# Optimization experiments

Hardware: AMD Instinct MI355X
Metric: run time of the kernel (lower is better)

The kernel has to match this reference:

```python
"""Hybrid autoregressive decoder trunk (DEPTH identical layers).

Per layer:
  h = RMSNorm(x)
  one combined input projection of h, columns partitioned into
    [MLA q-latent | MLA kv-latent | MLA shared rope key | HGRN2 q | HGRN2 forget | HGRN2 input | HGRN2 output gate | gate_A | gate_B]
  branch A: multi-head latent attention (low-rank q and kv, decoupled rotary key), causal softmax attention
  branch B: HGRN2 gated linear recurrence with state expansion (chunkwise), grouped RMSNorm and swish output gate
  merged = sigmoid(gate_A) * P_A(A) + sigmoid(gate_B) * P_B(B);  x = x + W_o merged
  x = x + W_down( silu(g) * u ),  [g, u] = causal depthwise conv3( W_up RMSNorm(x) )
Final RMSNorm.

Inputs: x (BATCH, SEQ, D_MODEL) float32, positions (BATCH, SEQ) int32, per-layer weights stacked on a leading DEPTH axis.
Output: (BATCH, SEQ, D_MODEL).
"""
import jax, jax.numpy as jnp
from jax import lax
import numpy as np

D_MODEL = 2048
BATCH = 1
SEQ = 8192
DEPTH = 4

MLA_HEADS = D_MODEL // 128
Q_LORA = 512
KV_LORA = 512
NOPE_DIM = 128
ROPE_DIM = 64
V_DIM = 128
ROPE_THETA = 10000.0
Q_BLOCK = 128
MASK_VALUE = -1e30
HGRN_HEADS = D_MODEL // 128
HGRN_DK = 128
HGRN_DV = 128
HGRN_K = HGRN_HEADS * HGRN_DK
HGRN_V = HGRN_HEADS * HGRN_DV
CHUNK = 64
MIN_FORGET = 1e-30
D_FF = ((8 * D_MODEL // 3 + 255) // 256) * 256
CONV_WIDTH = 3
EPS = 1e-6
IN_SPLITS = (Q_LORA, KV_LORA, ROPE_DIM, HGRN_K, HGRN_K, HGRN_V, HGRN_V, D_MODEL, D_MODEL)
IN_WIDTH = sum(IN_SPLITS)


def rmsnorm(x, g):
    xf = x.astype(jnp.float32)
    y = xf * lax.rsqrt(jnp.mean(xf * xf, axis=-1, keepdims=True) + EPS)
    return (y * g.astype(jnp.float32)).astype(x.dtype)


def rope_tables(positions):
    inv_freq = ROPE_THETA ** (-jnp.arange(0, ROPE_DIM, 2, dtype=jnp.float32) / ROPE_DIM)
    ang = positions.astype(jnp.float32)[..., None] * inv_freq
    return jnp.cos(ang)[:, :, None, :], jnp.sin(ang)[:, :, None, :]


def apply_rope(x, cos, sin):
    xf = x.astype(jnp.float32)
    x1, x2 = jnp.split(xf, 2, axis=-1)
    return jnp.concatenate([x1 * cos - x2 * sin, x2 * cos + x1 * sin], axis=-1).astype(x.dtype)


def causal_block_attention(q, k, v):
    B, S, H, Dqk = q.shape
    nb = S // Q_BLOCK
    scale = Dqk ** -0.5
    qb = q.reshape(B, nb, Q_BLOCK, H, Dqk).transpose(1, 0, 2, 3, 4)
    key_pos = jnp.arange(S)

    def one_block(args):
        q_blk, blk = args
        s = jnp.einsum('bqhd,bkhd->bhqk', q_blk, k).astype(jnp.float32) * scale
        q_pos = blk * Q_BLOCK + jnp.arange(Q_BLOCK)
        s = jnp.where(key_pos[None, :] <= q_pos[:, None], s, MASK_VALUE)
        p = jax.nn.softmax(s, axis=-1).astype(v.dtype)
        return jnp.einsum('bhqk,bkhd->bqhd', p, v)

    out = lax.map(one_block, (qb, jnp.arange(nb)))
    return out.transpose(1, 0, 2, 3, 4).reshape(B, S, H, v.shape[-1])


def hgrn2_chunkwise(q, k, log_f, v):
    B, S, H, DK = q.shape
    DV = v.shape[-1]
    nc = S // CHUNK

    def to_chunks(t):
        return t.astype(jnp.float32).reshape(B, nc, CHUNK, H, t.shape[-1]).transpose(1, 0, 3, 2, 4)

    qc, kc, gc, vc = to_chunks(q), to_chunks(k), to_chunks(log_f), to_chunks(v)
    causal = jnp.tril(jnp.ones((CHUNK, CHUNK), dtype=bool))[:, :, None]

    def step(state, inp):
        q_, k_, g_, v_ = inp
        b = jnp.cumsum(g_, axis=-2)
        diff = b[..., :, None, :] - b[..., None, :, :]
        decay = jnp.where(causal, jnp.exp(jnp.where(causal, diff, 0.0)), 0.0)
        scores = jnp.einsum('bhtd,bhsd,bhtsd->bhts', q_, k_, decay)
        o_intra = jnp.einsum('bhts,bhsv->bhtv', scores, v_)
        o_inter = jnp.einsum('bhtd,bhdv->bhtv', q_ * jnp.exp(b), state)
        b_last = b[..., -1:, :]
        k_dec = k_ * jnp.exp(b_last - b)
        new_state = state * jnp.exp(b_last[..., 0, :])[..., None] + jnp.einsum('bhsd,bhsv->bhdv', k_dec, v_)
        return new_state, o_intra + o_inter

    state0 = jnp.zeros((B, H, DK, DV), jnp.float32)
    _, out = lax.scan(step, state0, (qc, kc, gc, vc))
    return out.transpose(1, 0, 3, 2, 4).reshape(B, S, H, DV)


def causal_dwconv(u, w, b):
    S = u.shape[1]
    up = jnp.pad(u, ((0, 0), (CONV_WIDTH - 1, 0), (0, 0)))
    y = b
    for j in range(CONV_WIDTH):
        y = y + w[j] * up[:, j:j + S, :]
    return y


def setup_inputs(seed: int = 0) -> dict:
    key = jax.random.key(seed)
    ks = jax.random.split(key, 24)
    f32 = jnp.float32

    def nrm(k, shape, scale):
        return jax.random.normal(k, shape, f32) * scale

    def gain(k, shape):
        return 1.0 + 0.02 * jax.random.normal(k, shape, f32)

    res_scale = (2.0 * DEPTH) ** -0.5
    x = jax.random.normal(ks[0], (BATCH, SEQ, D_MODEL), f32)
    offsets = jax.random.randint(ks[1], (BATCH, 1), 0, 4096, dtype=jnp.int32)
    positions = offsets + jnp.arange(SEQ, dtype=jnp.int32)[None, :]
    return {
        "x": x,
        "positions": positions,
        "attn_norm_g": gain(ks[2], (DEPTH, D_MODEL)),
        "w_in": nrm(ks[3], (DEPTH, D_MODEL, IN_WIDTH), D_MODEL ** -0.5),
        "q_norm_g": gain(ks[4], (DEPTH, Q_LORA)),
        "w_uq": nrm(ks[5], (DEPTH, Q_LORA, MLA_HEADS * (NOPE_DIM + ROPE_DIM)), Q_LORA ** -0.5),
        "kv_norm_g": gain(ks[6], (DEPTH, KV_LORA)),
        "w_ukv": nrm(ks[7], (DEPTH, KV_LORA, MLA_HEADS * (NOPE_DIM + V_DIM)), KV_LORA ** -0.5),
        "hgrn_lb_logits": nrm(ks[8], (DEPTH, HGRN_K), 0.5),
        "hgrn_out_norm_g": gain(ks[9], (DEPTH, HGRN_DV)),
        "w_branch_a": nrm(ks[10], (DEPTH, MLA_HEADS * V_DIM, D_MODEL), (MLA_HEADS * V_DIM) ** -0.5),
        "w_branch_b": nrm(ks[11], (DEPTH, HGRN_V, D_MODEL), HGRN_V ** -0.5),
        "w_out": nrm(ks[12], (DEPTH, D_MODEL, D_MODEL), D_MODEL ** -0.5 * res_scale),
        "ffn_norm_g": gain(ks[13], (DEPTH, D_MODEL)),
        "w_up": nrm(ks[14], (DEPTH, D_MODEL, 2 * D_FF), D_MODEL ** -0.5),
        "conv_w": nrm(ks[15], (DEPTH, CONV_WIDTH, 2 * D_FF), CONV_WIDTH ** -0.5),
        "conv_b": nrm(ks[16], (DEPTH, 2 * D_FF), 0.01),
        "w_down": nrm(ks[17], (DEPTH, D_FF, D_MODEL), D_FF ** -0.5 * res_scale),
        "final_norm_g": gain(ks[18], (D_MODEL,)),
    }


def reference(x, positions, attn_norm_g, w_in, q_norm_g, w_uq, kv_norm_g, w_ukv, hgrn_lb_logits,
              hgrn_out_norm_g, w_branch_a, w_branch_b, w_out, ffn_norm_g, w_up, conv_w, conv_b,
              w_down, final_norm_g):
    B, S, _ = x.shape
    cos, sin = rope_tables(positions)
    p = jax.nn.softmax(hgrn_lb_logits.astype(jnp.float32), axis=0)
    lower_bounds = jnp.cumsum(p, axis=0) - p[0]
    split_points = [int(s) for s in np.cumsum(IN_SPLITS)[:-1]]

    for l in range(DEPTH):
        h = rmsnorm(x, attn_norm_g[l])
        proj = h @ w_in[l]
        c_q, c_kv, k_rope, hq, hf, hi, hg, gate_a, gate_b = jnp.split(proj, split_points, axis=-1)

        q = (rmsnorm(c_q, q_norm_g[l]) @ w_uq[l]).reshape(B, S, MLA_HEADS, NOPE_DIM + ROPE_DIM)
        kv = (rmsnorm(c_kv, kv_norm_g[l]) @ w_ukv[l]).reshape(B, S, MLA_HEADS, NOPE_DIM + V_DIM)
        q_nope, q_pe = q[..., :NOPE_DIM], q[..., NOPE_DIM:]
        k_nope, v = kv[..., :NOPE_DIM], kv[..., NOPE_DIM:]
        q_pe = apply_rope(q_pe, cos, sin)
        k_pe = jnp.broadcast_to(apply_rope(k_rope[:, :, None, :], cos, sin), (B, S, MLA_HEADS, ROPE_DIM))
        attn = causal_block_attention(jnp.concatenate([q_nope, q_pe], axis=-1),
                                      jnp.concatenate([k_nope, k_pe], axis=-1), v)
        attn = attn.reshape(B, S, MLA_HEADS * V_DIM)

        lb = lower_bounds[l]
        z = hf.astype(jnp.float32)
        forget = lb + (1.0 - lb) * jax.nn.sigmoid(z)
        log_f = jnp.log(jnp.maximum(forget, MIN_FORGET))
        k_in = 1.0 - forget
        rec = hgrn2_chunkwise(jax.nn.silu(hq).reshape(B, S, HGRN_HEADS, HGRN_DK),
                              k_in.reshape(B, S, HGRN_HEADS, HGRN_DK),
                              log_f.reshape(B, S, HGRN_HEADS, HGRN_DK),
                              hi.reshape(B, S, HGRN_HEADS, HGRN_DV)).astype(x.dtype)
        rec = rmsnorm(rec, hgrn_out_norm_g[l]) * jax.nn.silu(hg.reshape(B, S, HGRN_HEADS, HGRN_DV))
        rec = rec.reshape(B, S, HGRN_V)

        merged = (jax.nn.sigmoid(gate_a) * (attn @ w_branch_a[l])
                  + jax.nn.sigmoid(gate_b) * (rec @ w_branch_b[l]))
        x = x + merged @ w_out[l]

        h = rmsnorm(x, ffn_norm_g[l])
        u = causal_dwconv(h @ w_up[l], conv_w[l], conv_b[l])
        g, up = jnp.split(u, 2, axis=-1)
        x = x + (jax.nn.silu(g) * up) @ w_down[l]

    return rmsnorm(x, final_norm_g)
```

## Files before the change

### kernel.hip

```cpp
#include <hip/hip_runtime.h>
#include <cstdio>
#include <cstdint>
namespace pg8 {
#define PG8_LAS __attribute__((address_space(3)))
typedef unsigned short bf16_t;
typedef short bf16x8 __attribute__((ext_vector_type(8)));
typedef float f32x4 __attribute__((ext_vector_type(4)));
typedef unsigned u32x4 __attribute__((ext_vector_type(4)));
constexpr int BM = 256, BK = 64, HALF = 128, HTB = HALF * BK * 2  , STAGE_BYTES = 8 * HTB, NXCD = 8, WGM = 8;

__host__ __device__ __forceinline__ int lds_byte(int r, int c) { const int st = (r >> 4) * 2 + (c >> 5), rr = r & 15, cc = c & 31, ob = rr * 64 + cc * 2; return st * 1024 + (ob ^ (((ob >> 9) & 1) << 5)); }
__host__ __device__ __forceinline__ void stage_rc(int b, int& R, int& C) { const int st = b / 1024, sb = b % 1024, swz = sb ^ (((sb >> 9) & 1) << 5); R = (st >> 1) * 16 + swz / 64; C = (st & 1) * 32 + (swz % 64) / 2; }
__host__ __device__ __forceinline__ int perm32(int rho) { const int n = rho >> 4, i = rho & 15; return 8 * (i >> 2) + 4 * n + (i & 3); }

struct Unit { int pm, pn; };
struct Gemm { const bf16_t* A; const bf16_t* Bt; int M, N, K, lda, ldb; int mstep = BM; };

struct StaticOrder {
    int nM, nN, nwg, G, c;
    __host__ __device__ void init(int M, int N, int G_, int c_) { nM = M / BM; nN = N / BM; nwg = nM * nN; G = G_; c = c_; }
    __host__ __device__ bool next(int i, Unit& u) const {
        const long L = (long)i * G + c; if (L >= nwg) return false;
        int wgid = (int)L; { const int q = nwg / NXCD, r = nwg % NXCD, xcd = wgid % NXCD, off = wgid / NXCD; wgid = (xcd < r ? xcd * (q + 1) : r * (q + 1) + (xcd - r) * q) + off; }
        const int nig = WGM * nN, gid = wgid / nig, fm = gid * WGM, gsz = (nM - fm) < WGM ? (nM - fm) : WGM;
// ... 213 lines not shown
    b[2] = v1[2] * cs[3] - v1[3] * sn[3]; b[3] = v1[3] * cs[3] + v1[2] * sn[3];
    v0 = a; v1 = b;
}

struct EpiIn {
    static constexpr bool PERM = true, AFTER_DRAIN = false;
    unsigned char* ws;
    __device__ __forceinline__ void operator()(const f32x4 (&acc)[2][2][4][2], const Unit& u, int wr, int wc, int fr, int fq) const {
        const int pn = u.pn, row0 = u.pm * BM + wr * 64 + fr, lc = wc * 32 + 8 * fq;
        if (pn == 4) {
            if (wc < 2) {
                const float* COS = (const float*)(ws + WS_COS); const float* SIN = (const float*)(ws + WS_SIN); bf16_t* KPE = (bf16_t*)(ws + WS_KPE);
#pragma unroll
                for (int ai = 0; ai < 2; ++ai)
#pragma unroll
                    for (int m = 0; m < 4; ++m) { const int row = row0 + ai * HALF + m * 16;
                        f32x4 v0 = acc[ai][0][m][0], v1 = acc[ai][0][m][1];
                        const f32x4 cs = *(const f32x4*)(COS + (size_t)row * 32 + wc * 16 + 4 * fq), sn = *(const f32x4*)(SIN + (size_t)row * 32 + wc * 16 + 4 * fq);
                        rope8(v0, v1, cs, sn);
                        *(u32x4*)(KPE + (size_t)row * 64 + lc) = pack8(v0, v1);
                        if (m & 1) asm volatile("" ::: "memory"); }
            }
        } else if (pn >= 13 && pn < 21) {
            float* HF = (float*)(ws + WS_HF);
#pragma unroll
            for (int ai = 0; ai < 2; ++ai)
#pragma unroll
                for (int m = 0; m < 4; ++m) { float* rp = HF + (size_t)(row0 + ai * HALF + m * 16) * 2048 + (pn - 13) * 256 + lc;
#pragma unroll
                    for (int bj = 0; bj < 2; ++bj) { *(f32x4*)(rp + bj * HALF) = acc[ai][bj][m][0]; *(f32x4*)(rp + bj * HALF + 4) = acc[ai][bj][m][1]; } }
        } else {
            bf16_t* base; int ldc, act;
            if (pn < 4) { base = (bf16_t*)(ws + WS_CQKV) + pn * 256; ldc = 1024; act = 0; }
            else { const int gi = (pn < 13) ? 0 : ((pn - 13) >> 3), ct = (pn < 13) ? (pn - 5) : ((pn - 13) & 7);
                   base = (bf16_t*)(ws + WS_HQ + (size_t)gi * GSTRIDE) + ct * 256; ldc = 2048; act = (gi <= 1) ? 1 : 2; }
#pragma unroll
            for (int ai = 0; ai < 2; ++ai)
#pragma unroll
                for (int m = 0; m < 4; ++m) { bf16_t* rp = base + (size_t)(row0 + ai * HALF + m * 16) * ldc + lc;
#pragma unroll
                    for (int bj = 0; bj < 2; ++bj) { f32x4 v0 = acc[ai][bj][m][0], v1 = acc[ai][bj][m][1];
                        if (act == 1) { v0 = silu4(v0); v1 = silu4(v1); }
                        else if (act == 2) { v0 = sigm4(v0); v1 = sigm4(v1); }
                        *(u32x4*)(rp + bj * HALF) = pack8(v0, v1); } }
        }
    }
};
struct EpiStore {
    static constexpr bool PERM = true, AFTER_DRAIN = false;
    bf16_t* O; int ldc;
    __device__ __forceinline__ void operator()(const f32x4 (&acc)[2][2][4][2], const Unit& u, int wr, int wc, int fr, int fq) const {
        const int row0 = u.pm * BM + wr * 64 + fr, col0 = u.pn * BM + wc * 32 + 8 * fq;
#pragma unroll
// ... 17 lines not shown
                for (int m = 0; m < 4; ++m)
#pragma unroll
                    for (int bj = 0; bj < 2; ++bj) *(u32x4*)(base + (size_t)(row0 + ai * HALF + m * 16) * 2048 + bj * HALF) = pack8(acc[ai][bj][m][0] * QSCALE, acc[ai][bj][m][1] * QSCALE);
        } else {
            const float* COS = (const float*)(ws + WS_COS); const float* SIN = (const float*)(ws + WS_SIN);
            bf16_t* base = (bf16_t*)(ws + WS_QR) + (pn - 8) * 256 + lc; const int p0 = (wc & 1) * 16 + 4 * fq;
#pragma unroll
            for (int ai = 0; ai < 2; ++ai)
#pragma unroll
                for (int m = 0; m < 4; ++m) { const int row = row0 + ai * HALF + m * 16;
                    const f32x4 cs = *(const f32x4*)(COS + (size_t)row * 32 + p0), sn = *(const f32x4*)(SIN + (size_t)row * 32 + p0);
#pragma unroll
                    for (int bj = 0; bj < 2; ++bj) { f32x4 v0 = acc[ai][bj][m][0] * QSCALE, v1 = acc[ai][bj][m][1] * QSCALE; rope8(v0, v1, cs, sn);
                        *(u32x4*)(base + (size_t)row * 1024 + bj * HALF) = pack8(v0, v1); }
                    if (m & 1) asm volatile("" ::: "memory"); }
        }
    }
};
struct EpiGateA {
    static constexpr bool PERM = true, AFTER_DRAIN = false;
    unsigned char* ws;
    __device__ __forceinline__ void operator()(const f32x4 (&acc)[2][2][4][2], const Unit& u, int wr, int wc, int fr, int fq) const {
        const int row0 = u.pm * BM + wr * 64 + fr, col0 = u.pn * BM + wc * 32 + 8 * fq;
        const bf16_t* G = (const bf16_t*)(ws + WS_GA); float* M1 = (float*)(ws + WS_M1);
#pragma unroll
        for (int ai = 0; ai < 2; ++ai)
#pragma unroll
            for (int m = 0; m < 4; ++m) { const size_t off = (size_t)(row0 + ai * HALF + m * 16) * 2048 + col0;
#pragma unroll
                for (int bj = 0; bj < 2; ++bj) { const u32x4 g = *(const u32x4*)(G + off + bj * HALF);
                    const f32x4 g0 = {bflo(g.x), bfhi(g.x), bflo(g.y), bfhi(g.y)}, g1 = {bflo(g.z), bfhi(g.z), bflo(g.w), bfhi(g.w)};
                    *(f32x4*)(M1 + off + bj * HALF) = acc[ai][bj][m][0] * g0; *(f32x4*)(M1 + off + bj * HALF + 4) = acc[ai][bj][m][1] * g1; }
                if (m & 1) asm volatile("" ::: "memory"); }
    }
};
struct EpiGateB {
    static constexpr bool PERM = true, AFTER_DRAIN = false;
    unsigned char* ws;
    __device__ __forceinline__ void operator()(const f32x4 (&acc)[2][2][4][2], const Unit& u, int wr, int wc, int fr, int fq) const {
        const int row0 = u.pm * BM + wr * 64 + fr, col0 = u.pn * BM + wc * 32 + 8 * fq;
        const bf16_t* G = (const bf16_t*)(ws + WS_GB); const float* M1 = (const float*)(ws + WS_M1); bf16_t* O = (bf16_t*)(ws + WS_MRG);
#pragma unroll
        for (int ai = 0; ai < 2; ++ai)
#pragma unroll
            for (int m = 0; m < 4; ++m) { const size_t off = (size_t)(row0 + ai * HALF + m * 16) * 2048 + col0;
#pragma unroll
                for (int bj = 0; bj < 2; ++bj) { const u32x4 g = *(const u32x4*)(G + off + bj * HALF);
                    const f32x4 g0 = {bflo(g.x), bfhi(g.x), bflo(g.y), bfhi(g.y)}, g1 = {bflo(g.z), bfhi(g.z), bflo(g.w), bfhi(g.w)};
                    const f32x4 m0 = *(const f32x4*)(M1 + off + bj * HALF), m1 = *(const f32x4*)(M1 + off + bj * HALF + 4);
                    *(u32x4*)(O + off + bj * HALF) = pack8(m0 + acc[ai][bj][m][0] * g0, m1 + acc[ai][bj][m][1] * g1); }
                if (m & 1) asm volatile("" ::: "memory"); }
    }
};
struct EpiRes {
    static constexpr bool PERM = true, AFTER_DRAIN = false;
    float* X;
    __device__ __forceinline__ void operator()(const f32x4 (&acc)[2][2][4][2], const Unit& u, int wr, int wc, int fr, int fq) const {
        const int row0 = u.pm * BM + wr * 64 + fr, col0 = u.pn * BM + wc * 32 + 8 * fq;
#pragma unroll
        for (int ai = 0; ai < 2; ++ai)
#pragma unroll
            for (int m = 0; m < 4; ++m) { float* rp = X + (size_t)(row0 + ai * HALF + m * 16) * 2048 + col0;
#pragma unroll
                for (int bj = 0; bj < 2; ++bj) { const f32x4 a = *(const f32x4*)(rp + bj * HALF), b = *(const f32x4*)(rp + bj * HALF + 4);
                    *(f32x4*)(rp + bj * HALF) = a + acc[ai][bj][m][0]; *(f32x4*)(rp + bj * HALF + 4) = b + acc[ai][bj][m][1]; }
                if (m & 1) asm volatile("" ::: "memory"); }
    }
};

__device__ __forceinline__ float dpp_shr1(float fill, float v) { return __builtin_bit_cast(float, __builtin_amdgcn_update_dpp(__builtin_bit_cast(int, fill), __builtin_bit_cast(int, v), 0x111, 0xf, 0xf, false)); }
__device__ __forceinline__ float dpp_shr2(float fill, float v) { return __builtin_bit_cast(float, __builtin_amdgcn_update_dpp(__builtin_bit_cast(int, fill), __builtin_bit_cast(int, v), 0x112, 0xf, 0xf, false)); }
__device__ __forceinline__ float dpp_ror1(float v) { return __builtin_bit_cast(float, __builtin_amdgcn_update_dpp(0, __builtin_bit_cast(int, v), 0x121, 0xf, 0xf, false)); }
__device__ __forceinline__ float dpp_ror2(float v) { return __builtin_bit_cast(float, __builtin_amdgcn_update_dpp(0, __builtin_bit_cast(int, v), 0x122, 0xf, 0xf, false)); }
struct EpiConv {
    static constexpr bool PERM = true, AFTER_DRAIN = false;
    bf16_t* ACT; const float* cw; const float* cb; PG8_LAS float* EX;
    __device__ __forceinline__ void operator()(const f32x4 (&acc)[2][2][4][2], const Unit& u, int wr, int wc, int fr, int fq) const {
        const int lc = wc * 32 + 8 * fq;
        if (fr >= 14) {
#pragma unroll
            for (int ai = 0; ai < 2; ++ai)
#pragma unroll
                for (int bj = 0; bj < 2; ++bj)
#pragma unroll
                    for (int n = 0; n < 2; ++n) *(PG8_LAS f32x4*)(EX + ((2 * ai + wr) * 2 + (fr - 14)) * 256 + bj * HALF + lc + 4 * n) = acc[ai][bj][3][n];
        }
        asm volatile("s_waitcnt lgkmcnt(0)" ::: "memory"); __builtin_amdgcn_s_barrier(); asm volatile("" ::: "memory");
        const int ch0 = u.pn * HALF + lc;
        const int trow0 = u.pm * 254 - 2 + wr * 64 + fr;
#pragma unroll
        for (int n = 0; n < 2; ++n) {
            const int ch = ch0 + 4 * n;
            const f32x4 g0 = *(const f32x4*)(cw + ch), g1 = *(const f32x4*)(cw + DFF2 + ch), g2 = *(const f32x4*)(cw + 2 * DFF2 + ch), gb = *(const f32x4*)(cb + ch);
            const f32x4 u0 = *(const f32x4*)(cw + DFF + ch), u1 = *(const f32x4*)(cw + DFF2 + DFF + ch), u2 = *(const f32x4*)(cw + 2 * DFF2 + DFF + ch), ub = *(const f32x4*)(cb + DFF + ch);
#pragma unroll
            for (int ai = 0; ai < 2; ++ai) {
                const int b = 2 * ai + wr;
                f32x4 f1g = {0.f, 0.f, 0.f, 0.f}, f2g = f1g, f1u = f1g, f2u = f1g;
                if (b > 0) { const PG8_LAS float* e63 = EX + ((b - 1) * 2 + 1) * 256 + lc + 4 * n; const PG8_LAS float* e2 = EX + ((b - 1) * 2 + (fr == 0 ? 0 : 1)) * 256 + lc + 4 * n;
                    f1g = *(const PG8_LAS f32x4*)e63; f2g = *(const PG8_LAS f32x4*)e2; f1u = *(const PG8_LAS f32x4*)(e63 + HALF); f2u = *(const PG8_LAS f32x4*)(e2 + HALF); }
#pragma unroll
                for (int m = 0; m < 4; ++m) {
                    const f32x4 cg = acc[ai][0][m][n], cu = acc[ai][1][m][n];
                    if (m > 0) { const f32x4 pg = acc[ai][0][m - 1][n], pu = acc[ai][1][m - 1][n];
#pragma unroll
                        for (int i = 0; i < 4; ++i) { f1g[i] = dpp_ror1(pg[i]); f2g[i] = dpp_ror2(pg[i]); f1u[i] = dpp_ror1(pu[i]); f2u[i] = dpp_ror2(pu[i]); } }
                    f32x4 r;
#pragma unroll
                    for (int i = 0; i < 4; ++i) { const float G = gb[i] + g0[i] * dpp_shr2(f2g[i], cg[i]) + g1[i] * dpp_shr1(f1g[i], cg[i]) + g2[i] * cg[i];
                                                  const float U = ub[i] + u0[i] * dpp_shr2(f2u[i], cu[i]) + u1[i] * dpp_shr1(f1u[i], cu[i]) + u2[i] * cu[i];
                                                  r[i] = G * sigm(G) * U; }
                    const int t = trow0 + ai * HALF + m * 16;
                    if (t >= u.pm * 254 && t < S_) { v2u_t w; w.x = cvt_pk_bf16(r[0], r[1]); w.y = cvt_pk_bf16(r[2], r[3]); *(v2u_t*)(ACT + (size_t)t * DFF + ch) = w; }
                }
            }
        }
    }
// ... 175 lines not shown
            if (valid) {
                const bf16* kn = KN + (size_t)j * 2048 + h * 128; const bf16* kp = KPE + (size_t)j * 64;
#pragma unroll 4
                for (int c = 0; c < 24; ++c) { const v4u w = (c < 16) ? *(const v4u*)(kn + c * 8) : *(const v4u*)(kp + (c - 16) * 8); const LAS float* qq = qs + c * 8;
                    s += bflo(w.x) * qq[0] + bfhi(w.x) * qq[1] + bflo(w.y) * qq[2] + bfhi(w.y) * qq[3] + bflo(w.z) * qq[4] + bfhi(w.z) * qq[5] + bflo(w.w) * qq[6] + bfhi(w.w) * qq[7]; }
            } else s = -__builtin_inff();
            const float mn = fmaxf(m, wave_max(s)); const float alpha = __builtin_amdgcn_exp2f(m - mn); const float p = valid ? __builtin_amdgcn_exp2f(s - mn) : 0.f;
            l = l * alpha + wave_sum(p); m = mn; o0 *= alpha; o1 *= alpha;
#pragma unroll
            for (int c = 0; c < 8; ++c) { const v4u a = *(const v4u*)(v0p + j0 + c * 8), b = *(const v4u*)(v1p + j0 + c * 8);
                const float p0 = __builtin_bit_cast(float, __builtin_amdgcn_readlane(__builtin_bit_cast(int, p), c * 8 + 0)), p1 = __builtin_bit_cast(float, __builtin_amdgcn_readlane(__builtin_bit_cast(int, p), c * 8 + 1));
                const float p2 = __builtin_bit_cast(float, __builtin_amdgcn_readlane(__builtin_bit_cast(int, p), c * 8 + 2)), p3 = __builtin_bit_cast(float, __builtin_amdgcn_readlane(__builtin_bit_cast(int, p), c * 8 + 3));
                const float p4 = __builtin_bit_cast(float, __builtin_amdgcn_readlane(__builtin_bit_cast(int, p), c * 8 + 4)), p5 = __builtin_bit_cast(float, __builtin_amdgcn_readlane(__builtin_bit_cast(int, p), c * 8 + 5));
                const float p6 = __builtin_bit_cast(float, __builtin_amdgcn_readlane(__builtin_bit_cast(int, p), c * 8 + 6)), p7 = __builtin_bit_cast(float, __builtin_amdgcn_readlane(__builtin_bit_cast(int, p), c * 8 + 7));
                o0 += p0 * bflo(a.x) + p1 * bfhi(a.x) + p2 * bflo(a.y) + p3 * bfhi(a.y) + p4 * bflo(a.z) + p5 * bfhi(a.z) + p6 * bflo(a.w) + p7 * bfhi(a.w);
                o1 += p0 * bflo(b.x) + p1 * bfhi(b.x) + p2 * bflo(b.y) + p3 * bfhi(b.y) + p4 * bflo(b.z) + p5 * bfhi(b.z) + p6 * bflo(b.w) + p7 * bfhi(b.w); }
        }
        const float il = 1.f / l;
        *(unsigned*)(ATT + (size_t)q * 2048 + h * 128 + 2 * lane) = pk2(o0 * il, o1 * il);
        asm volatile("" ::: "memory");
    }
}
__device__ __forceinline__ void hgrn_naive(unsigned char* ws, int layer, int gw, int ngw, int lane) {
    const bf16* HQ = (const bf16*)(ws + WS_HQ); const float* HF = (const float*)(ws + WS_HF); const bf16* VTH = (const bf16*)(ws + WS_VTH);
    const float* LB = (const float*)(ws + WS_LB) + layer * 2048; float* RR = (float*)(ws + WS_RRAW);
    for (int item = gw; item < NH * 128; item += ngw) {
        const int h = item >> 7, e = item & 127, ch = h * 128 + 2 * lane;
        const float lb0 = LB[ch], lb1 = LB[ch + 1];
        float s0 = 0.f, s1 = 0.f;
        const bf16* vp = VTH + (size_t)(h * 128 + e) * S_;
        for (int t0 = 0; t0 < S_; t0 += 8) {
            const v4u vv = *(const v4u*)(vp + t0);
            const float vt[8] = {bflo(vv.x), bfhi(vv.x), bflo(vv.y), bfhi(vv.y), bflo(vv.z), bfhi(vv.z), bflo(vv.w), bfhi(vv.w)};
            float ov = 0.f;
#pragma unroll
            for (int i = 0; i < 8; ++i) { const size_t off = (size_t)(t0 + i) * 2048 + ch;
                const f32x2 z = *(const f32x2*)(HF + off); const unsigned qq = *(const unsigned*)(HQ + off);
                const float f0 = lb0 + (1.f - lb0) * sigm(z.x), f1 = lb1 + (1.f - lb1) * sigm(z.y);
                s0 = fmaxf(f0, 1e-30f) * s0 + (1.f - f0) * vt[i]; s1 = fmaxf(f1, 1e-30f) * s1 + (1.f - f1) * vt[i];
                const float o = wave_sum(bflo(qq) * s0 + bfhi(qq) * s1);
                ov = (lane == i) ? o : ov; }
            if (lane < 8) RR[(size_t)(t0 + lane) * 2048 + h * 128 + e] = ov;
        }
    }
}
__device__ __forceinline__ void hgrn_normgate(unsigned char* ws, const float* gain, int gw, int ngw, int lane) {
    const float* RR = (const float*)(ws + WS_RRAW); const bf16* HG = (const bf16*)(ws + WS_HG); bf16* REC = (bf16*)(ws + WS_REC);
// ... 103 lines not shown
                                       B0 = *(const LAS bf16x8*)(sb + kfo + (2 * (g) + 1) * 2048); B1 = *(const LAS bf16x8*)(sb + kfo + (2 * (g) + 1) * 2048 + 512); } while (0)
#define FA_KMM(g, A0, A1, B0, B1) do { p0 = __builtin_amdgcn_mfma_f32_32x32x16_bf16(A0, qr[2 * (g)], p0, 0, 0, 0); p1 = __builtin_amdgcn_mfma_f32_32x32x16_bf16(A1, qr[2 * (g)], p1, 0, 0, 0); \
                                       p0 = __builtin_amdgcn_mfma_f32_32x32x16_bf16(B0, qr[2 * (g) + 1], p0, 0, 0, 0); p1 = __builtin_amdgcn_mfma_f32_32x32x16_bf16(B1, qr[2 * (g) + 1], p1, 0, 0, 0); } while (0)
                        bf16x8 xa0, xa1, xb0, xb1, ya0, ya1, yb0, yb1;
                        FA_KLD(0, xa0, xa1, xb0, xb1); __builtin_amdgcn_sched_barrier(0);
                        FA_KLD(1, ya0, ya1, yb0, yb1); __builtin_amdgcn_sched_barrier(0); FA_KMM(0, xa0, xa1, xb0, xb1); __builtin_amdgcn_sched_barrier(0);
                        FA_KLD(2, xa0, xa1, xb0, xb1); __builtin_amdgcn_sched_barrier(0); FA_KMM(1, ya0, ya1, yb0, yb1); __builtin_amdgcn_sched_barrier(0);
                        FA_KLD(3, ya0, ya1, yb0, yb1); __builtin_amdgcn_sched_barrier(0); FA_KMM(2, xa0, xa1, xb0, xb1); __builtin_amdgcn_sched_barrier(0);
                        FA_KLD(4, xa0, xa1, xb0, xb1); __builtin_amdgcn_sched_barrier(0); FA_KMM(3, ya0, ya1, yb0, yb1); __builtin_amdgcn_sched_barrier(0);
                        FA_KLD(5, ya0, ya1, yb0, yb1); __builtin_amdgcn_sched_barrier(0); FA_KMM(4, xa0, xa1, xb0, xb1); __builtin_amdgcn_sched_barrier(0);
                        FA_KMM(5, ya0, ya1, yb0, yb1);
#undef FA_KLD
#undef FA_KMM
                    }
                    if (64 * t + 63 > qw) {
                        const int kb = 64 * t + 8 * hi - q;
#pragma unroll
                        for (int r = 0; r < 16; ++r) { const int dk = kb + 16 * (r >> 3) + (r & 7); if (dk > 0) p0[r] = -__builtin_inff(); if (dk + 32 > 0) p1[r] = -__builtin_inff(); }
                    }
                    float mx = fmaxf(p0[0], p1[0]);
#pragma unroll
                    for (int r = 1; r < 16; ++r) mx = fmaxf(mx, fmaxf(p0[r], p1[r]));
                    mx = hmax(mx);
                    { const float mn = fmaxf(m, mx), alpha = __builtin_amdgcn_exp2f(m - mn); m = mn; l *= alpha;
#pragma unroll
                        for (int e = 0; e < 4; ++e)
#pragma unroll
                            for (int r = 0; r < 16; ++r) o[e][r] *= alpha; }
                    float ps = 0.f;
#pragma unroll
                    for (int r = 0; r < 16; ++r) { p0[r] = __builtin_amdgcn_exp2f(p0[r] - m); p1[r] = __builtin_amdgcn_exp2f(p1[r] - m); ps += p0[r] + p1[r]; }
                    l += ps;
                    const bf16x8 pf0 = pk8(p0, 0), pf1 = pk8(p0, 8), pf2 = pk8(p1, 0), pf3 = pk8(p1, 8);
                    const LAS unsigned char* vb0 = sb + vfo + ((0 ^ vbb) << 5); const LAS unsigned char* vb1 = sb + vfo + ((1 ^ vbb) << 5);
                    const LAS unsigned char* vb2 = sb + vfo + ((2 ^ vbb) << 5); const LAS unsigned char* vb3 = sb + vfo + ((3 ^ vbb) << 5);
#pragma unroll
                    for (int e = 0; e < 4; ++e) {
                        const bf16x8 a0 = *(const LAS bf16x8*)(vb0 + e * 4096), a1 = *(const LAS bf16x8*)(vb1 + e * 4096), a2 = *(const LAS bf16x8*)(vb2 + e * 4096), a3 = *(const LAS bf16x8*)(vb3 + e * 4096);
                        o[e] = __builtin_amdgcn_mfma_f32_32x32x16_bf16(a0, pf0, o[e], 0, 0, 0); o[e] = __builtin_amdgcn_mfma_f32_32x32x16_bf16(a1, pf1, o[e], 0, 0, 0);
                        o[e] = __builtin_amdgcn_mfma_f32_32x32x16_bf16(a2, pf2, o[e], 0, 0, 0); o[e] = __builtin_amdgcn_mfma_f32_32x32x16_bf16(a3, pf3, o[e], 0, 0, 0); }
                }
            }
            const float il = 1.0f / hsum(l);
            bf16* op = ATT + (size_t)q * 2048 + h * 128 + 4 * hi;
#pragma unroll
            for (int e = 0; e < 4; ++e)
#pragma unroll
                for (int g4 = 0; g4 < 4; ++g4) { v2u wv; wv.x = pg8::cvt_pk_bf16(o[e][4 * g4] * il, o[e][4 * g4 + 1] * il); wv.y = pg8::cvt_pk_bf16(o[e][4 * g4 + 2] * il, o[e][4 * g4 + 3] * il);
                    *(v2u*)(op + e * 32 + g4 * 8) = wv; }
            __syncthreads();
        }
#undef FA_ISSUE
    }
}
}

namespace hg {
typedef float f32x16 __attribute__((ext_vector_type(16)));
constexpr int L_TOT = 0, L_KT = 4096;
constexpr int L_QA = 4096, L_QB = 20480, L_KA0 = 28672, L_KA1 = 36864, L_SSP = 53248;
__device__ __forceinline__ float log2_(float x) { return __builtin_amdgcn_logf(x); }
__device__ __forceinline__ float exp2_(float x) { return __builtin_amdgcn_exp2f(x); }
__device__ __forceinline__ bf16x8 pk8(const f32x16& p, int b) {
    v4u w; w.x = pg8::cvt_pk_bf16(p[b], p[b + 1]); w.y = pg8::cvt_pk_bf16(p[b + 2], p[b + 3]); w.z = pg8::cvt_pk_bf16(p[b + 4], p[b + 5]); w.w = pg8::cvt_pk_bf16(p[b + 6], p[b + 7]);
    return __builtin_bit_cast(bf16x8, w);
}
#define HG_GATES(HFp, lbv, t0, h) \
    float kk[16], bl[16]; { float run_ = 0.f; const float* zp_ = (HFp) + (size_t)((t0) + 16 * tg) * 2048 + (h) * 128 + d; \
      _Pragma("unroll") for (int i = 0; i < 16; ++i) { const float z_ = zp_[(size_t)i * 2048]; const float f_ = (lbv) + (1.f - (lbv)) * sigm(z_); kk[i] = 1.f - f_; run_ += log2_(fmaxf(f_, 1e-30f)); bl[i] = run_; } }

__device__ __forceinline__ void pass1(unsigned char* ws, LAS unsigned char* lds, int layer, int vcu, int G) {
    int tid = threadIdx.x; asm volatile("" : "+v"(tid));
    const int lane = tid & 63, w = __builtin_amdgcn_readfirstlane(tid >> 6), d = tid & 127, tg = tid >> 7, r32 = lane & 31, hi = lane >> 5;
    const float* HF = (const float*)(ws + WS_HF); const bf16* VTH = (const bf16*)(ws + WS_VTH); bf16* HU = (bf16*)(ws + WS_HU); float* GAM = (float*)(ws + WS_RRAW);
    const float* LB = (const float*)(ws + WS_LB) + layer * 2048;
    LAS float* tot = (LAS float*)(lds + L_TOT); LAS unsigned char* KT = lds + L_KT;
    const int fsw = (d >> 1) & 7, fsr = (r32 >> 1) & 7, et = w >> 1, dt0 = 2 * (w & 1);
    for (int unit = vcu; unit < NH * 128; unit += G) {
        const int h = unit >> 7, c = unit & 127, t0 = c * 64;
        const float lb = LB[h * 128 + d];
        HG_GATES(HF, lb, t0, h);
        tot[tg * 128 + d] = bl[15];
        __syncthreads();
        float pre = 0.f, all = 0.f;
#pragma unroll
        for (int j = 0; j < 4; ++j) { const float v = tot[j * 128 + d]; pre += (j < tg) ? v : 0.f; all += v; }
        { float kh[16];
#pragma unroll
          for (int i = 0; i < 16; ++i) kh[i] = kk[i] * exp2_(all - (pre + bl[i]));
          v4u c0, c1; c0.x = pk2(kh[0], kh[1]); c0.y = pk2(kh[2], kh[3]); c0.z = pk2(kh[4], kh[5]); c0.w = pk2(kh[6], kh[7]);
          c1.x = pk2(kh[8], kh[9]); c1.y = pk2(kh[10], kh[11]); c1.z = pk2(kh[12], kh[13]); c1.w = pk2(kh[14], kh[15]);
          *(LAS v4u*)(KT + d * 128 + (((2 * tg) ^ fsw) << 4)) = c0; *(LAS v4u*)(KT + d * 128 + (((2 * tg + 1) ^ fsw) << 4)) = c1; }
        if (tg == 0) GAM[(size_t)(h * 128 + c) * 128 + d] = exp2_(all);
        bf16x8 af[4];
#pragma unroll
        for (int ks = 0; ks < 4; ++ks) af[ks] = *(const bf16x8*)(VTH + (size_t)(h * 128 + 32 * et + r32) * S_ + t0 + 16 * ks + 8 * hi);
        __syncthreads();
// ... 4 lines not shown
#pragma unroll
            for (int ks = 0; ks < 4; ++ks) { const bf16x8 bq = *(const LAS bf16x8*)(KT + (32 * dt + r32) * 128 + (((2 * ks + hi) ^ fsr) << 4)); acc = __builtin_amdgcn_mfma_f32_32x32x16_bf16(af[ks], bq, acc, 0, 0, 0); }
            bf16* up = HU + ((size_t)(h * 128 + c) * 128 + 32 * et + 4 * hi) * 128 + 32 * dt + r32;
#pragma unroll
            for (int r = 0; r < 16; ++r) up[(size_t)((r & 3) + 8 * (r >> 2)) * 128] = (bf16)f2bf(acc[r]); }
        __syncthreads();
    }
}
__device__ __forceinline__ void scan(unsigned char* ws, int gtid, int nthr) {
    const bf16* HU = (const bf16*)(ws + WS_HU); const float* GAM = (const float*)(ws + WS_RRAW); bf16* HS = (bf16*)(ws + WS_HS);
    for (int idx = gtid; idx < NH * 128 * 64; idx += nthr) {
        const int h = idx >> 13, e = (idx >> 6) & 127, d = 2 * (idx & 63);
        float s0 = 0.f, s1 = 0.f;
#pragma unroll 8
        for (int c = 0; c < 128; ++c) { const size_t base = ((size_t)(h * 128 + c) * 128 + e) * 128 + d;
            *(unsigned*)(HS + base) = pk2(s0, s1);
            const unsigned u = *(const unsigned*)(HU + base); const f32x2 gm = *(const f32x2*)(GAM + (size_t)(h * 128 + c) * 128 + d);
            s0 = gm.x * s0 + bflo(u); s1 = gm.y * s1 + bfhi(u); }
    }
}
__device__ __forceinline__ void pass3(unsigned char* ws, LAS unsigned char* lds, const float* gain, int layer, int vcu, int G) {
    int tid = threadIdx.x; asm volatile("" : "+v"(tid));
    const int lane = tid & 63, w = __builtin_amdgcn_readfirstlane(tid >> 6), d = tid & 127, tg = tid >> 7, r32 = lane & 31, hi = lane >> 5;
    const float* HF = (const float*)(ws + WS_HF); const bf16* HQ = (const bf16*)(ws + WS_HQ); const bf16* HG = (const bf16*)(ws + WS_HG); const bf16* VTH = (const bf16*)(ws + WS_VTH);
    const bf16* HS = (const bf16*)(ws + WS_HS); bf16* REC = (bf16*)(ws + WS_REC); const float* LB = (const float*)(ws + WS_LB) + layer * 2048;
    LAS float* tot = (LAS float*)(lds + L_TOT); LAS float* SSP = (LAS float*)(lds + L_SSP);
    const int et = w & 3, tb = w >> 2, pr = (r32 & 0x13) | ((r32 & 4) << 1) | ((r32 & 8) >> 1);
    const int eo = (d >> 3) * 16, ei = (d & 7) * 2;
    for (int unit = vcu; unit < NH * 128; unit += G) {
        const int h = unit >> 7, c = unit & 127, t0 = c * 64;
        const float lb = LB[h * 128 + d];
        HG_GATES(HF, lb, t0, h);
        float qv[16];
        { const bf16* qp = HQ + (size_t)(t0 + 16 * tg) * 2048 + h * 128 + d;
#pragma unroll
          for (int i = 0; i < 16; ++i) qv[i] = __builtin_bit_cast(float, (unsigned)qp[(size_t)i * 2048] << 16); }
        tot[tg * 128 + d] = bl[15];
        __syncthreads();
        const float t_0 = tot[d], t_1 = tot[128 + d], t_2 = tot[256 + d];
        const float pre = (tg > 0 ? t_0 : 0.f) + (tg > 1 ? t_1 : 0.f) + (tg > 2 ? t_2 : 0.f), b31 = t_0 + t_1;
#pragma unroll
        for (int i = 0; i < 16; ++i) { const float b = pre + bl[i]; const int row = 16 * tg + i;
            *(LAS bf16*)(lds + L_QA + eo * 64 + row * 16 + ei) = (bf16)f2bf(qv[i] * exp2_(b));
            *(LAS bf16*)(lds + L_KA1 + eo * 64 + row * 16 + ei) = (bf16)f2bf(kk[i] * exp2_(b31 - b));
            if (tg < 2) *(LAS bf16*)(lds + L_KA0 + eo * 32 + row * 16 + ei) = (bf16)f2bf(kk[i] * exp2_(-b));
            else *(LAS bf16*)(lds + L_QB + eo * 32 + (row - 32) * 16 + ei) = (bf16)f2bf(qv[i] * exp2_(b - b31)); }
        __syncthreads();
// ... 110 lines not shown
          while (it < NIT) {
              const int it1 = it + ngw; if (it1 < NIT) { T_DECODE(it1, tb); T_LOAD(tb, vb); }
              T_PROC(ta, va);
              if (it1 >= NIT) break;
              const int it2 = it1 + ngw; if (it2 < NIT) { T_DECODE(it2, ta); T_LOAD(ta, va); }
              T_PROC(tb, vb);
              it = it2; } }
#undef T_DECODE
#undef T_LOAD
#undef T_PROC
        { const GAS int* pos = (const GAS int*)INP(I_POS); float* COS = (float*)(ws + WS_COS); float* SIN = (float*)(ws + WS_SIN);
          for (int i = vcu * NTHR + tid; i < S_ * 32; i += G * NTHR) { const float ang = (float)pos[i >> 5] * c_invf[i & 31]; float sn, cs; sincos_f64(ang, sn, cs); COS[i] = cs; SIN[i] = sn; } }
        { const GAS float* lg = (const GAS float*)INP(I_LBL); float* LB = (float*)(ws + WS_LB);
          for (int c = vcu * NTHR + tid; c < 2048; c += G * NTHR) { const float a0 = lg[c], a1 = lg[2048 + c], a2 = lg[4096 + c], a3 = lg[6144 + c];
              const float mx = fmaxf(fmaxf(a0, a1), fmaxf(a2, a3)); const float e0 = expf(a0 - mx), e1 = expf(a1 - mx), e2 = expf(a2 - mx), e3 = expf(a3 - mx); const float inv = 1.f / (e0 + e1 + e2 + e3);
              LB[c] = 0.f; LB[2048 + c] = e1 * inv; LB[4096 + c] = (e1 + e2) * inv; LB[6144 + c] = (e1 + e2 + e3) * inv; } }
        for (int i = vcu * NTHR + tid; i < 2 * DM / 8; i += G * NTHR) *(GAS v4u*)(ws + WS_XN - 2 * DM * 2 + (size_t)i * 16) = (v4u){0u, 0u, 0u, 0u};
        for (int m = gw; m < S_; m += ngw) rms_row_to_bf16(INP(I_X) + (size_t)m * DM, INP(I_ANG), (bf16*)(ws + WS_XN) + (size_t)m * DM, X + (size_t)m * DM, lane);
    }
    XBAR(bar);

    for (int l = 0; l < DEPTH; ++l) {
        unsigned char* wl = ws + WS_W + (size_t)l * LW;
#define lane_l ({ int l_ = lane; asm volatile("" : "+v"(l_)); l_; })
        GAS unsigned char* wsg_ = (GAS unsigned char*)ws; GAS float* xg_ = (GAS float*)X; int Gl = G, bxl = bx, gwl = gw, ngwl = ngw, vcul = vcu;
        asm volatile("" : "+s"(wsg_), "+s"(Gl), "+s"(bxl), "+s"(gwl), "+s"(ngwl), "+s"(vcul), "+s"(xg_));
        unsigned char* wsl = (unsigned char*)wsg_; float* Xl = (float*)xg_;
        for (int rep = 0; rep < REPS(1); ++rep)
        { pg8::Gemm g{(const pg8::bf16_t*)(wsl + WS_XN), (const pg8::bf16_t*)(wl + LW_IN), S_, NNAT, DM, DM, DM}; pg8::StaticOrder S; S.init(S_, NNAT, Gl, bxl);
          pg8::EpiIn E{wsl}; pg8::gemm_phase<pg8::EpiIn, pg8::StaticOrder, true, true>(lds + RING_OFF, g, S, E); }
        { pg8::Gemm g{(const pg8::bf16_t*)(wl + LW_IN) + (size_t)NNAT * DM, (const pg8::bf16_t*)(wsl + WS_XN), 2048, S_, DM, DM, DM}; pg8::StaticOrder S; S.init(2048, S_, Gl, bxl);
          pg8::EpiStore E{(pg8::bf16_t*)(wsl + WS_VTH), S_}; pg8::gemm_phase<pg8::EpiStore, pg8::StaticOrder, true, true>(lds + RING_OFF, g, S, E); }
        XBAR(bar);
        for (int rep = 0; rep < REPS(3); ++rep) for (int m = gwl; m < S_; m += ngwl) latent_norm_row((bf16*)(wsl + WS_CQKV) + (size_t)m * 1024, lane_l);
        XBAR(bar);
        for (int rep = 0; rep < REPS(6); ++rep) {
        { pg8::Gemm g{(const pg8::bf16_t*)(wsl + WS_CQKV), (const pg8::bf16_t*)(wl + LW_UQ), S_, 3072, QL, 1024, QL}; pg8::StaticOrder S; S.init(S_, 3072, Gl, bxl);
          pg8::EpiQ E{wsl}; pg8::gemm_phase<pg8::EpiQ, pg8::StaticOrder, true, true>(lds + RING_OFF, g, S, E); }
        { pg8::Gemm g{(const pg8::bf16_t*)(wsl + WS_CQKV) + 512, (const pg8::bf16_t*)(wl + LW_K), S_, 2048, KVL, 1024, KVL}; pg8::StaticOrder S; S.init(S_, 2048, Gl, bxl);
          pg8::EpiStore E{(pg8::bf16_t*)(wsl + WS_KN), 2048}; pg8::gemm_phase<pg8::EpiStore, pg8::StaticOrder, true, true>(lds + RING_OFF, g, S, E); }
        { pg8::Gemm g{(const pg8::bf16_t*)(wl + LW_V), (const pg8::bf16_t*)(wsl + WS_CQKV) + 512, 2048, S_, KVL, KVL, 1024}; pg8::StaticOrder S; S.init(2048, S_, Gl, bxl);
          pg8::EpiStore E{(pg8::bf16_t*)(wsl + WS_VT), S_}; pg8::gemm_phase<pg8::EpiStore, pg8::StaticOrder, true, true>(lds + RING_OFF, g, S, E); }
        }
#if NAIVE_HGRN
        hgrn_naive(wsl, l, gwl, ngwl, lane_l);
        XBAR(bar);
#else
// ... 62 lines not shown
```

Measured before the change: 8.373 ms.

## Store forget logits in fp16, gate-A partial in bf16, lazy softmax rescale

Stores the HGRN forget-gate pre-activations as fp16 instead of fp32, and the gate-A partial merge buffer as bf16 instead of fp32. Both changes halve the global traffic these intermediates cost when written and read back. It also adds a conditional online-softmax rescale that skips the rescale unless the max grows past a threshold, and reorders the PV MFMA loop so each P fragment feeds four independent accumulators. Smaller tweaks use global address-space pointers for conv weights and recompute the lane index. Lower precision in the forget logits and merge partial may cost some accuracy.

```diff
diff --git a/kernel.hip b/kernel.hip
--- a/kernel.hip
+++ b/kernel.hip
@@ -259,13 +259,16 @@
                         if (m & 1) asm volatile("" ::: "memory"); }
             }
         } else if (pn >= 13 && pn < 21) {
-            float* HF = (float*)(ws + WS_HF);
+            _Float16* HF = (_Float16*)(ws + WS_HF);
+            typedef _Float16 h8 __attribute__((ext_vector_type(8)));
 #pragma unroll
             for (int ai = 0; ai < 2; ++ai)
 #pragma unroll
-                for (int m = 0; m < 4; ++m) { float* rp = HF + (size_t)(row0 + ai * HALF + m * 16) * 2048 + (pn - 13) * 256 + lc;
-#pragma unroll
-                    for (int bj = 0; bj < 2; ++bj) { *(f32x4*)(rp + bj * HALF) = acc[ai][bj][m][0]; *(f32x4*)(rp + bj * HALF + 4) = acc[ai][bj][m][1]; } }
+                for (int m = 0; m < 4; ++m) { _Float16* rp = HF + (size_t)(row0 + ai * HALF + m * 16) * 2048 + (pn - 13) * 256 + lc;
+#pragma unroll
+                    for (int bj = 0; bj < 2; ++bj) { const f32x4 a = acc[ai][bj][m][0], b = acc[ai][bj][m][1];
+                        h8 hv = {(_Float16)a[0], (_Float16)a[1], (_Float16)a[2], (_Float16)a[3], (_Float16)b[0], (_Float16)b[1], (_Float16)b[2], (_Float16)b[3]};
+                        *(h8*)(rp + bj * HALF) = hv; } }
         } else {
             bf16_t* base; int ldc, act;
             if (pn < 4) { base = (bf16_t*)(ws + WS_CQKV) + pn * 256; ldc = 1024; act = 0; }
@@ -329,7 +332,7 @@
     unsigned char* ws;
     __device__ __forceinline__ void operator()(const f32x4 (&acc)[2][2][4][2], const Unit& u, int wr, int wc, int fr, int fq) const {
         const int row0 = u.pm * BM + wr * 64 + fr, col0 = u.pn * BM + wc * 32 + 8 * fq;
-        const bf16_t* G = (const bf16_t*)(ws + WS_GA); float* M1 = (float*)(ws + WS_M1);
+        const bf16_t* G = (const bf16_t*)(ws + WS_GA); bf16_t* M1 = (bf16_t*)(ws + WS_M1);
 #pragma unroll
         for (int ai = 0; ai < 2; ++ai)
 #pragma unroll
@@ -337,7 +340,7 @@
 #pragma unroll
                 for (int bj = 0; bj < 2; ++bj) { const u32x4 g = *(const u32x4*)(G + off + bj * HALF);
                     const f32x4 g0 = {bflo(g.x), bfhi(g.x), bflo(g.y), bfhi(g.y)}, g1 = {bflo(g.z), bfhi(g.z), bflo(g.w), bfhi(g.w)};
-                    *(f32x4*)(M1 + off + bj * HALF) = acc[ai][bj][m][0] * g0; *(f32x4*)(M1 + off + bj * HALF + 4) = acc[ai][bj][m][1] * g1; }
+                    *(u32x4*)(M1 + off + bj * HALF) = pack8(acc[ai][bj][m][0] * g0, acc[ai][bj][m][1] * g1); }
                 if (m & 1) asm volatile("" ::: "memory"); }
     }
 };
@@ -346,7 +349,7 @@
     unsigned char* ws;
     __device__ __forceinline__ void operator()(const f32x4 (&acc)[2][2][4][2], const Unit& u, int wr, int wc, int fr, int fq) const {
         const int row0 = u.pm * BM + wr * 64 + fr, col0 = u.pn * BM + wc * 32 + 8 * fq;
-        const bf16_t* G = (const bf16_t*)(ws + WS_GB); const float* M1 = (const float*)(ws + WS_M1); bf16_t* O = (bf16_t*)(ws + WS_MRG);
+        const bf16_t* G = (const bf16_t*)(ws + WS_GB); const bf16_t* M1 = (const bf16_t*)(ws + WS_M1); bf16_t* O = (bf16_t*)(ws + WS_MRG);
 #pragma unroll
         for (int ai = 0; ai < 2; ++ai)
 #pragma unroll
@@ -354,7 +357,7 @@
 #pragma unroll
                 for (int bj = 0; bj < 2; ++bj) { const u32x4 g = *(const u32x4*)(G + off + bj * HALF);
                     const f32x4 g0 = {bflo(g.x), bfhi(g.x), bflo(g.y), bfhi(g.y)}, g1 = {bflo(g.z), bfhi(g.z), bflo(g.w), bfhi(g.w)};
-                    const f32x4 m0 = *(const f32x4*)(M1 + off + bj * HALF), m1 = *(const f32x4*)(M1 + off + bj * HALF + 4);
+                    const u32x4 mv = *(const u32x4*)(M1 + off + bj * HALF); const f32x4 m0 = {bflo(mv.x), bfhi(mv.x), bflo(mv.y), bfhi(mv.y)}, m1 = {bflo(mv.z), bfhi(mv.z), bflo(mv.w), bfhi(mv.w)};
                     *(u32x4*)(O + off + bj * HALF) = pack8(m0 + acc[ai][bj][m][0] * g0, m1 + acc[ai][bj][m][1] * g1); }
                 if (m & 1) asm volatile("" ::: "memory"); }
     }
@@ -398,8 +401,9 @@
 #pragma unroll
         for (int n = 0; n < 2; ++n) {
             const int ch = ch0 + 4 * n;
-            const f32x4 g0 = *(const f32x4*)(cw + ch), g1 = *(const f32x4*)(cw + DFF2 + ch), g2 = *(const f32x4*)(cw + 2 * DFF2 + ch), gb = *(const f32x4*)(cb + ch);
-            const f32x4 u0 = *(const f32x4*)(cw + DFF + ch), u1 = *(const f32x4*)(cw + DFF2 + DFF + ch), u2 = *(const f32x4*)(cw + 2 * DFF2 + DFF + ch), ub = *(const f32x4*)(cb + DFF + ch);
+            typedef const __attribute__((address_space(1))) f32x4* gv4; const __attribute__((address_space(1))) float* cwg = (const __attribute__((address_space(1))) float*)cw; const __attribute__((address_space(1))) float* cbg = (const __attribute__((address_space(1))) float*)cb;
+            const f32x4 g0 = *(gv4)(cwg + ch), g1 = *(gv4)(cwg + DFF2 + ch), g2 = *(gv4)(cwg + 2 * DFF2 + ch), gb = *(gv4)(cbg + ch);
+            const f32x4 u0 = *(gv4)(cwg + DFF + ch), u1 = *(gv4)(cwg + DFF2 + DFF + ch), u2 = *(gv4)(cwg + 2 * DFF2 + DFF + ch), ub = *(gv4)(cbg + DFF + ch);
 #pragma unroll
             for (int ai = 0; ai < 2; ++ai) {
                 const int b = 2 * ai + wr;
@@ -621,7 +625,7 @@
     }
 }
 __device__ __forceinline__ void hgrn_naive(unsigned char* ws, int layer, int gw, int ngw, int lane) {
-    const bf16* HQ = (const bf16*)(ws + WS_HQ); const float* HF = (const float*)(ws + WS_HF); const bf16* VTH = (const bf16*)(ws + WS_VTH);
+    const bf16* HQ = (const bf16*)(ws + WS_HQ); const _Float16* HF = (const _Float16*)(ws + WS_HF); const bf16* VTH = (const bf16*)(ws + WS_VTH);
     const float* LB = (const float*)(ws + WS_LB) + layer * 2048; float* RR = (float*)(ws + WS_RRAW);
     for (int item = gw; item < NH * 128; item += ngw) {
         const int h = item >> 7, e = item & 127, ch = h * 128 + 2 * lane;
@@ -771,7 +775,7 @@
 #pragma unroll
                     for (int r = 1; r < 16; ++r) mx = fmaxf(mx, fmaxf(p0[r], p1[r]));
                     mx = hmax(mx);
-                    { const float mn = fmaxf(m, mx), alpha = __builtin_amdgcn_exp2f(m - mn); m = mn; l *= alpha;
+                    if (__any(mx > m + THR)) { const float mn = fmaxf(m, mx), alpha = __builtin_amdgcn_exp2f(m - mn); m = mn; l *= alpha;
 #pragma unroll
                         for (int e = 0; e < 4; ++e)
 #pragma unroll
@@ -783,11 +787,11 @@
                     const bf16x8 pf0 = pk8(p0, 0), pf1 = pk8(p0, 8), pf2 = pk8(p1, 0), pf3 = pk8(p1, 8);
                     const LAS unsigned char* vb0 = sb + vfo + ((0 ^ vbb) << 5); const LAS unsigned char* vb1 = sb + vfo + ((1 ^ vbb) << 5);
                     const LAS unsigned char* vb2 = sb + vfo + ((2 ^ vbb) << 5); const LAS unsigned char* vb3 = sb + vfo + ((3 ^ vbb) << 5);
-#pragma unroll
-                    for (int e = 0; e < 4; ++e) {
-                        const bf16x8 a0 = *(const LAS bf16x8*)(vb0 + e * 4096), a1 = *(const LAS bf16x8*)(vb1 + e * 4096), a2 = *(const LAS bf16x8*)(vb2 + e * 4096), a3 = *(const LAS bf16x8*)(vb3 + e * 4096);
-                        o[e] = __builtin_amdgcn_mfma_f32_32x32x16_bf16(a0, pf0, o[e], 0, 0, 0); o[e] = __builtin_amdgcn_mfma_f32_32x32x16_bf16(a1, pf1, o[e], 0, 0, 0);
-                        o[e] = __builtin_amdgcn_mfma_f32_32x32x16_bf16(a2, pf2, o[e], 0, 0, 0); o[e] = __builtin_amdgcn_mfma_f32_32x32x16_bf16(a3, pf3, o[e], 0, 0, 0); }
+#define FA_PVK(vb, pf) do { const bf16x8 a0 = *(const LAS bf16x8*)((vb)), a1 = *(const LAS bf16x8*)((vb) + 4096), a2 = *(const LAS bf16x8*)((vb) + 8192), a3 = *(const LAS bf16x8*)((vb) + 12288); \
+                        o[0] = __builtin_amdgcn_mfma_f32_32x32x16_bf16(a0, pf, o[0], 0, 0, 0); o[1] = __builtin_amdgcn_mfma_f32_32x32x16_bf16(a1, pf, o[1], 0, 0, 0); \
+                        o[2] = __builtin_amdgcn_mfma_f32_32x32x16_bf16(a2, pf, o[2], 0, 0, 0); o[3] = __builtin_amdgcn_mfma_f32_32x32x16_bf16(a3, pf, o[3], 0, 0, 0); } while (0)
+                    FA_PVK(vb0, pf0); FA_PVK(vb1, pf1); FA_PVK(vb2, pf2); FA_PVK(vb3, pf3);
+#undef FA_PVK
                 }
             }
             const float il = 1.0f / hsum(l);
@@ -815,13 +819,13 @@
     return __builtin_bit_cast(bf16x8, w);
 }
 #define HG_GATES(HFp, lbv, t0, h) \
-    float kk[16], bl[16]; { float run_ = 0.f; const float* zp_ = (HFp) + (size_t)((t0) + 16 * tg) * 2048 + (h) * 128 + d; \
-      _Pragma("unroll") for (int i = 0; i < 16; ++i) { const float z_ = zp_[(size_t)i * 2048]; const float f_ = (lbv) + (1.f - (lbv)) * sigm(z_); kk[i] = 1.f - f_; run_ += log2_(fmaxf(f_, 1e-30f)); bl[i] = run_; } }
+    float kk[16], bl[16]; { float run_ = 0.f; const _Float16* zp_ = (HFp) + (size_t)((t0) + 16 * tg) * 2048 + (h) * 128 + d; \
+      _Pragma("unroll") for (int i = 0; i < 16; ++i) { const float z_ = (float)zp_[(size_t)i * 2048]; const float f_ = (lbv) + (1.f - (lbv)) * sigm(z_); kk[i] = 1.f - f_; run_ += log2_(fmaxf(f_, 1e-30f)); bl[i] = run_; } }
 
 __device__ __forceinline__ void pass1(unsigned char* ws, LAS unsigned char* lds, int layer, int vcu, int G) {
     int tid = threadIdx.x; asm volatile("" : "+v"(tid));
     const int lane = tid & 63, w = __builtin_amdgcn_readfirstlane(tid >> 6), d = tid & 127, tg = tid >> 7, r32 = lane & 31, hi = lane >> 5;
-    const float* HF = (const float*)(ws + WS_HF); const bf16* VTH = (const bf16*)(ws + WS_VTH); bf16* HU = (bf16*)(ws + WS_HU); float* GAM = (float*)(ws + WS_RRAW);
+    const _Float16* HF = (const _Float16*)(ws + WS_HF); const bf16* VTH = (const bf16*)(ws + WS_VTH); bf16* HU = (bf16*)(ws + WS_HU); float* GAM = (float*)(ws + WS_RRAW);
     const float* LB = (const float*)(ws + WS_LB) + layer * 2048;
     LAS float* tot = (LAS float*)(lds + L_TOT); LAS unsigned char* KT = lds + L_KT;
     const int fsw = (d >> 1) & 7, fsr = (r32 >> 1) & 7, et = w >> 1, dt0 = 2 * (w & 1);
@@ -872,7 +876,7 @@
 __device__ __forceinline__ void pass3(unsigned char* ws, LAS unsigned char* lds, const float* gain, int layer, int vcu, int G) {
     int tid = threadIdx.x; asm volatile("" : "+v"(tid));
     const int lane = tid & 63, w = __builtin_amdgcn_readfirstlane(tid >> 6), d = tid & 127, tg = tid >> 7, r32 = lane & 31, hi = lane >> 5;
-    const float* HF = (const float*)(ws + WS_HF); const bf16* HQ = (const bf16*)(ws + WS_HQ); const bf16* HG = (const bf16*)(ws + WS_HG); const bf16* VTH = (const bf16*)(ws + WS_VTH);
+    const _Float16* HF = (const _Float16*)(ws + WS_HF); const bf16* HQ = (const bf16*)(ws + WS_HQ); const bf16* HG = (const bf16*)(ws + WS_HG); const bf16* VTH = (const bf16*)(ws + WS_VTH);
     const bf16* HS = (const bf16*)(ws + WS_HS); bf16* REC = (bf16*)(ws + WS_REC); const float* LB = (const float*)(ws + WS_LB) + layer * 2048;
     LAS float* tot = (LAS float*)(lds + L_TOT); LAS float* SSP = (LAS float*)(lds + L_SSP);
     const int et = w & 3, tb = w >> 2, pr = (r32 & 0x13) | ((r32 & 4) << 1) | ((r32 & 8) >> 1);
@@ -1029,7 +1033,7 @@
 
     for (int l = 0; l < DEPTH; ++l) {
         unsigned char* wl = ws + WS_W + (size_t)l * LW;
-#define lane_l ({ int l_ = lane; asm volatile("" : "+v"(l_)); l_; })
+#define lane_l ({ int l_ = (int)threadIdx.x; asm volatile("" : "+v"(l_)); l_ & 63; })
         GAS unsigned char* wsg_ = (GAS unsigned char*)ws; GAS float* xg_ = (GAS float*)X; int Gl = G, bxl = bx, gwl = gw, ngwl = ngw, vcul = vcu;
         asm volatile("" : "+s"(wsg_), "+s"(Gl), "+s"(bxl), "+s"(gwl), "+s"(ngwl), "+s"(vcul), "+s"(xg_));
         unsigned char* wsl = (unsigned char*)wsg_; float* Xl = (float*)xg_;
```

Measured after the change: 8.164 ms. -2.5%, faster.
